# Performance work log

Measured on AMD Instinct MI355X. Metric: run time of the kernel, lower is better.

The kernel has to match this reference:

```python
"""Two layers of a hybrid diffusion / flow-matching backbone over latent tokens with an un-noised context prefix.

Inputs:
  x     (BATCH, SEQ, D_MODEL)      noisy latent tokens (flattened GRID_W-wide grid)
  c     (BATCH, D_MODEL)           per-sample conditioning (timestep + pooled condition)
  ctx   (BATCH, CTX_LEN, D_MODEL)  context tokens (prefix through the same trunk weights)
  c_ctx (D_MODEL,)                 learned constant conditioning used for context tokens
  plus per-layer parameters stacked over DEPTH.
Output: (BATCH, SEQ, D_MODEL) latent stream after the final RMSNorm.

Each layer: adaLN-modulated RMSNorm -> ONE combined input projection whose columns are split into
three parallel head groups (windowed GQA with sink + axial 2-D rotary, Conformer convolution module,
multi-scale pooling mixer) -> concatenation over groups -> ONE output projection -> gated residual;
then adaLN-modulated RMSNorm -> SwiGLU FFN -> gated residual.
"""
import jax, jax.numpy as jnp
from jax import lax

D_MODEL = 1024
BATCH = 32
SEQ = 2048
DEPTH = 2

GRID_W = 64
CTX_LEN = 256
HEAD_DIM = 64
ATTN_W = D_MODEL // 2
CONV_W = D_MODEL // 4
POOL_W = D_MODEL // 4
MIX_W = ATTN_W + CONV_W + POOL_W
ATTN_HEADS = ATTN_W // HEAD_DIM
KV_HEADS = ATTN_HEADS // 4
KV_W = KV_HEADS * HEAD_DIM
IN_W = ATTN_W + 2 * KV_W + 2 * CONV_W + POOL_W
WINDOW = 128
Q_BLOCK = 128
SPAN = Q_BLOCK + 2 * WINDOW
CONV_KERNEL = 31
POOL_WINDOWS = (2, 4, 8, 16)
POOL_GROUP = POOL_W // len(POOL_WINDOWS)
ROPE_BASE = 10000.0
D_FF = -(-8 * D_MODEL // (3 * 256)) * 256
EPS = 1e-6
NEG = -1e30


def rms_norm(x, g):
    xf = x.astype(jnp.float32)
    y = xf * lax.rsqrt(jnp.mean(xf * xf, axis=-1, keepdims=True) + EPS)
    return (y * g.astype(jnp.float32)).astype(x.dtype)


def axial_rope_tables(n, dtype):
    rows = n // GRID_W
    row = jnp.repeat(jnp.arange(rows), GRID_W).astype(jnp.float32)
    col = jnp.tile(jnp.arange(GRID_W), rows).astype(jnp.float32)
    half = HEAD_DIM // 2
    inv = ROPE_BASE ** (-jnp.arange(0, half, 2, dtype=jnp.float32) / half)
    ar = row[:, None] * inv
    ac = col[:, None] * inv
    ang = jnp.concatenate([ar, ar, ac, ac], axis=-1)
    return jnp.cos(ang).astype(dtype), jnp.sin(ang).astype(dtype)


def apply_rope(x, cos, sin):
    xr = x.reshape(*x.shape[:-1], 2, 2, HEAD_DIM // 4)
    rot = jnp.stack([-xr[..., 1, :], xr[..., 0, :]], axis=-2).reshape(x.shape)
    return x * cos[:, None, :] + rot * sin[:, None, :]


def split_in(u):
    b, n, _ = u.shape
    q, k, v, cu, pu = jnp.split(
        u, [ATTN_W, ATTN_W + KV_W, ATTN_W + 2 * KV_W, ATTN_W + 2 * KV_W + 2 * CONV_W], axis=-1)
    return (q.reshape(b, n, ATTN_HEADS, HEAD_DIM), k.reshape(b, n, KV_HEADS, HEAD_DIM),
            v.reshape(b, n, KV_HEADS, HEAD_DIM), cu, pu)


def window_attention(q, k, v, k_ctx, v_ctx, sink):
    """Latent queries: one softmax over [sink, all context keys, latent keys within +-WINDOW].
    q (B,n,H,hd) k,v (B,n,KV,hd) k_ctx,v_ctx (B,L,KV,hd) sink (H,) -> (B,n,H*hd)"""
    b, n, h, hd = q.shape
    kvh = k.shape[2]
    grp = h // kvh
    n_ctx = k_ctx.shape[1]
    nb = n // Q_BLOCK
    scale = HEAD_DIM ** -0.5
    pad = ((0, 0), (WINDOW, WINDOW), (0, 0), (0, 0))
    k_pad = jnp.pad(k, pad)
    v_pad = jnp.pad(v, pad)
    sink_b = jnp.broadcast_to(sink.astype(jnp.float32).reshape(1, kvh, grp, 1, 1), (b, kvh, grp, Q_BLOCK, 1))

    def one_block(i):
        start = i * Q_BLOCK
        qb = lax.dynamic_slice_in_dim(q, start, Q_BLOCK, axis=1).reshape(b, Q_BLOCK, kvh, grp, hd)
        kb = lax.dynamic_slice_in_dim(k_pad, start, SPAN, axis=1)
        vb = lax.dynamic_slice_in_dim(v_pad, start, SPAN, axis=1)
        qpos = start + jnp.arange(Q_BLOCK)
        kpos = start - WINDOW + jnp.arange(SPAN)
        valid = ((jnp.abs(qpos[:, None] - kpos[None, :]) <= WINDOW)
                 & (kpos >= 0)[None, :] & (kpos < n)[None, :])
        s_loc = jnp.einsum('bqkgd,bjkd->bkgqj', qb, kb).astype(jnp.float32) * scale
        s_loc = jnp.where(valid, s_loc, NEG)
        s_ctx = jnp.einsum('bqkgd,bckd->bkgqc', qb, k_ctx).astype(jnp.float32) * scale
        p = jax.nn.softmax(jnp.concatenate([sink_b, s_ctx, s_loc], axis=-1), axis=-1).astype(v.dtype)
        o = (jnp.einsum('bkgqc,bckd->bqkgd', p[..., 1:1 + n_ctx], v_ctx)
             + jnp.einsum('bkgqj,bjkd->bqkgd', p[..., 1 + n_ctx:], vb))
        return o.reshape(b, Q_BLOCK, h * hd)

    o = lax.map(one_block, jnp.arange(nb))
    return jnp.moveaxis(o, 0, 1).reshape(b, n, h * hd)


def context_attention(qc, kc, vc, sink):
    """Context queries attend to all context keys (no position, no window) plus the sink."""
    b, n_ctx, h, hd = qc.shape
    kvh = kc.shape[2]
    grp = h // kvh
    qg = qc.reshape(b, n_ctx, kvh, grp, hd)
    s = jnp.einsum('bqkgd,bckd->bkgqc', qg, kc).astype(jnp.float32) * (HEAD_DIM ** -0.5)
    sink_b = jnp.broadcast_to(sink.astype(jnp.float32).reshape(1, kvh, grp, 1, 1), (b, kvh, grp, n_ctx, 1))
    p = jax.nn.softmax(jnp.concatenate([sink_b, s], axis=-1), axis=-1).astype(vc.dtype)
    o = jnp.einsum('bkgqc,bckd->bqkgd', p[..., 1:], vc)
    return o.reshape(b, n_ctx, h * hd)


def conv_module(u, dw, dw_b, ln_g, ln_b):
    """Conformer conv module up to the final pointwise map: GLU -> centred depthwise conv -> LayerNorm -> swish.
    u (B,n,2*CONV_W) -> (B,n,CONV_W); the final pointwise projection is the conv rows of w_out."""
    a, g = jnp.split(u, 2, axis=-1)
    h = a * jax.nn.sigmoid(g)
    h = lax.conv_general_dilated(
        h, dw[:, None, :], window_strides=(1,),
        padding=[(CONV_KERNEL // 2, CONV_KERNEL // 2)],
        dimension_numbers=('NWC', 'WIO', 'NWC'), feature_group_count=CONV_W) + dw_b
    hf = h.astype(jnp.float32)
    mu = jnp.mean(hf, axis=-1, keepdims=True)
    var = jnp.mean(jnp.square(hf - mu), axis=-1, keepdims=True)
    hn = (hf - mu) * lax.rsqrt(var + EPS) * ln_g.astype(jnp.float32) + ln_b.astype(jnp.float32)
    return jax.nn.silu(hn).astype(u.dtype)


def pool_mixer(p, w, scale):
    """Multi-scale centred mean pooling minus identity (cumulative-sum form), per-group linear, per-channel scale.
    p (B,n,POOL_W) -> (B,n,POOL_W)"""
    b, n, ch = p.shape
    t = jnp.arange(n)
    pf = p.astype(jnp.float32).reshape(b, n, len(POOL_WINDOWS), POOL_GROUP)
    cs = jnp.pad(jnp.cumsum(pf, axis=1), ((0, 0), (1, 0), (0, 0), (0, 0)))
    outs = []
    for gi, win in enumerate(POOL_WINDOWS):
        lo = jnp.maximum(t - win // 2, 0)
        hi = jnp.minimum(t + win - 1 - win // 2, n - 1)
        cg = cs[:, :, gi]
        mean = (cg[:, hi + 1] - cg[:, lo]) / (hi - lo + 1).astype(jnp.float32)[None, :, None]
        outs.append(mean - pf[:, :, gi])
    y = jnp.stack(outs, axis=2).astype(p.dtype)
    y = jnp.einsum('bsgc,gcd->bsgd', y, w).reshape(b, n, ch)
    return y * scale


def mixer_output(attn, cu, pu, w_out, dw, dw_b, ln_g, ln_b, pw, ps):
    conv = conv_module(cu, dw, dw_b, ln_g, ln_b)
    pool = pool_mixer(pu, pw, ps)
    return jnp.concatenate([attn, conv, pool], axis=-1) @ w_out


def swiglu(h, w_in, w_out):
    g, u = jnp.split(h @ w_in, 2, axis=-1)
    return (jax.nn.silu(g) * u) @ w_out


def setup_inputs(seed: int = 0) -> dict:
    key = jax.random.key(seed)
    ks = jax.random.split(key, 24)
    f32 = jnp.float32
    nrm = lambda k, shape, s: jax.random.normal(k, shape, f32) * s
    return {
        "x": nrm(ks[0], (BATCH, SEQ, D_MODEL), 1.0),
        "c": nrm(ks[1], (BATCH, D_MODEL), 1.0),
        "ctx": nrm(ks[2], (BATCH, CTX_LEN, D_MODEL), 1.0),
        "c_ctx": nrm(ks[3], (D_MODEL,), 1.0),
        "w_mod": nrm(ks[4], (DEPTH, D_MODEL, 6 * D_MODEL), 0.5 * D_MODEL ** -0.5),
        "b_mod": nrm(ks[5], (DEPTH, 6 * D_MODEL), 0.01),
        "norm1_g": 1.0 + nrm(ks[6], (DEPTH, D_MODEL), 0.05),
        "norm2_g": 1.0 + nrm(ks[7], (DEPTH, D_MODEL), 0.05),
        "w_in": nrm(ks[8], (DEPTH, D_MODEL, IN_W), D_MODEL ** -0.5),
        "conv_dw": nrm(ks[9], (DEPTH, CONV_KERNEL, CONV_W), CONV_KERNEL ** -0.5),
        "conv_dw_b": nrm(ks[10], (DEPTH, CONV_W), 0.01),
        "conv_ln_g": 1.0 + nrm(ks[11], (DEPTH, CONV_W), 0.05),
        "conv_ln_b": nrm(ks[12], (DEPTH, CONV_W), 0.01),
        "attn_sink": nrm(ks[13], (DEPTH, ATTN_HEADS), 0.5),
        "pool_w": nrm(ks[14], (DEPTH, len(POOL_WINDOWS), POOL_GROUP, POOL_GROUP), POOL_GROUP ** -0.5),
        "pool_scale": 1.0 + nrm(ks[15], (DEPTH, POOL_W), 0.05),
        "w_out": nrm(ks[16], (DEPTH, MIX_W, D_MODEL), MIX_W ** -0.5),
        "w_ffn_in": nrm(ks[17], (DEPTH, D_MODEL, 2 * D_FF), D_MODEL ** -0.5),
        "w_ffn_out": nrm(ks[18], (DEPTH, D_FF, D_MODEL), D_FF ** -0.5),
        "final_g": 1.0 + nrm(ks[19], (D_MODEL,), 0.05),
    }


def reference(x, c, ctx, c_ctx, w_mod, b_mod, norm1_g, norm2_g, w_in, conv_dw, conv_dw_b,
              conv_ln_g, conv_ln_b, attn_sink, pool_w, pool_scale, w_out, w_ffn_in, w_ffn_out, final_g):
    b, n, _ = x.shape
    n_ctx = ctx.shape[1]
    cos, sin = axial_rope_tables(n, x.dtype)
    cx = ctx
    for l in range(DEPTH):
        last = l == DEPTH - 1
        m = (jax.nn.silu(c) @ w_mod[l] + b_mod[l])[:, None, :]
        sh1, sc1, g1, sh2, sc2, g2 = jnp.split(m, 6, axis=-1)
        mc = jax.nn.silu(c_ctx) @ w_mod[l] + b_mod[l]
        csh1, csc1, cg1, csh2, csc2, cg2 = jnp.split(mc, 6)

        hl = rms_norm(x, norm1_g[l]) * (1.0 + sc1) + sh1
        hc = rms_norm(cx, norm1_g[l]) * (1.0 + csc1) + csh1
        q, k, v, cu, pu = split_in(hl @ w_in[l])
        if last:
            kvc = hc @ w_in[l][:, ATTN_W:ATTN_W + 2 * KV_W]
            kc, vc = [t.reshape(b, n_ctx, KV_HEADS, HEAD_DIM) for t in jnp.split(kvc, 2, axis=-1)]
        else:
            qc, kc, vc, cuc, puc = split_in(hc @ w_in[l])
        q = apply_rope(q, cos, sin)
        k = apply_rope(k, cos, sin)
        attn = window_attention(q, k, v, kc, vc, attn_sink[l])
        x = x + g1 * mixer_output(attn, cu, pu, w_out[l], conv_dw[l], conv_dw_b[l],
                                  conv_ln_g[l], conv_ln_b[l], pool_w[l], pool_scale[l])
        if not last:
            attn_c = context_attention(qc, kc, vc, attn_sink[l])
            cx = cx + cg1 * mixer_output(attn_c, cuc, puc, w_out[l], conv_dw[l], conv_dw_b[l],
                                         conv_ln_g[l], conv_ln_b[l], pool_w[l], pool_scale[l])

        x = x + g2 * swiglu(rms_norm(x, norm2_g[l]) * (1.0 + sc2) + sh2, w_ffn_in[l], w_ffn_out[l])
        if not last:
            cx = cx + cg2 * swiglu(rms_norm(cx, norm2_g[l]) * (1.0 + csc2) + csh2, w_ffn_in[l], w_ffn_out[l])
    return rms_norm(x, final_g)
```

## Files before the change

kernel.hip:

```cpp
#include <hip/hip_runtime.h>
#include <hip/hip_cooperative_groups.h>
#include <cstdio>
#include <cstdint>
namespace cg = cooperative_groups;
namespace pg8 {
#define PG8_LAS __attribute__((address_space(3)))
typedef unsigned short bf16_t;
typedef short bf16x8 __attribute__((ext_vector_type(8)));
typedef float f32x4 __attribute__((ext_vector_type(4)));
typedef unsigned u32x4 __attribute__((ext_vector_type(4)));
constexpr int BM = 256, BK = 64, HALF = 128, HTB = HALF * BK * 2  , STAGE_BYTES = 8 * HTB, NXCD = 8, WGM = 8;

__host__ __device__ __forceinline__ int lds_byte(int r, int c) { const int st = (r >> 4) * 2 + (c >> 5), rr = r & 15, cc = c & 31, ob = rr * 64 + cc * 2; return st * 1024 + (ob ^ (((ob >> 9) & 1) << 5)); }
__host__ __device__ __forceinline__ void stage_rc(int b, int& R, int& C) { const int st = b / 1024, sb = b % 1024, swz = sb ^ (((sb >> 9) & 1) << 5); R = (st >> 1) * 16 + swz / 64; C = (st & 1) * 32 + (swz % 64) / 2; }
__host__ __device__ __forceinline__ int perm32(int rho) { const int n = rho >> 4, i = rho & 15; return 8 * (i >> 2) + 4 * n + (i & 3); }

struct Unit { int pm, pn; };
struct Gemm { const bf16_t* A; const bf16_t* Bt; int M, N, K; };

struct StaticOrder {
    int nM, nN, nwg, G, c;
    __host__ __device__ void init(int M, int N, int G_, int c_) { nM = M / BM; nN = N / BM; nwg = nM * nN; G = G_; c = c_; }
    __host__ __device__ bool next(int i, Unit& u) const {
        const long L = (long)i * G + c; if (L >= nwg) return false;
// ... 155 lines not shown
        PG8_WAIT_V(2); PG8_BAR;
        PG8_STAGE(PG8_SB(1, 0), cB + kstep, voffB); PG8_STAGE(PG8_SA(1, 0), cA + kstep, voffA); PG8_STAGE(PG8_SB(1, 1), cB + hstep + kstep, voffB);
        PG8_WAIT_V(6); PG8_BAR;
    } else {
        PG8_STAGE(PG8_SB(0, 0), cB, voffB); PG8_STAGE(PG8_SA(0, 0), cA, voffA); PG8_STAGE(PG8_SB(0, 1), cB + hstep, voffB); PG8_STAGE(PG8_SA(0, 1), cA + hstep, voffA);
        if (wr == 1) PG8_BAR;
        PG8_WAIT_V(4); PG8_BAR;
        PG8_STAGE(PG8_SB(1, 0), cB + kstep, voffB); PG8_STAGE(PG8_SA(1, 0), cA + kstep, voffA); PG8_STAGE(PG8_SB(1, 1), cB + hstep + kstep, voffB);
        PG8_WAIT_V(6); PG8_BAR;
    }
    for (;;) {
        const bool has_next = S.next(ui + 1, nxt);
        const char* nA = has_next ? (const char*)g.A + (size_t)nxt.pm * tstep : cA; const char* nB = has_next ? (const char*)g.Bt + (size_t)nxt.pn * tstep : cB;
        for (int t = 0; t < nt; t += 2) {
            const bool last = (t == nt - 2);
            const char* a1 = cA + (size_t)(t + 1) * kstep;
            const char* a2 = last ? nA : cA + (size_t)(t + 2) * kstep; const char* b2 = last ? nB : cB + (size_t)(t + 2) * kstep;
            const char* a3 = a2 + kstep; const char* b3 = b2 + kstep;
            if (last && has_next) S.a_ready(nxt);
            if constexpr (SP2) {
            PG8_LDB(B0, 0, 0); PG8_LDB(B1, 0, 1); PG8_SCHED; PG8_LDA(At, 0, 0); PG8_STAGE(PG8_SA(1, 1), a1 + hstep, voffA);
            PG8_WAIT_V(8); PG8_WAIT_L(0); PG8_BAR; PG8_MMA(0, 0, At, B0); PG8_MMA(0, 1, At, B1); PG8_BAR; PG8_SCHED;
            PG8_LDA(At, 0, 1); PG8_STAGE(PG8_SB(0, 0), b2, voffB); PG8_STAGE(PG8_SB(0, 1), b2 + hstep, voffB); PG8_STAGE(PG8_SA(0, 0), a2, voffA);
            PG8_WAIT_V(8); PG8_WAIT_L(0); PG8_BAR; PG8_MMA(1, 0, At, B0); PG8_MMA(1, 1, At, B1); PG8_BAR; PG8_SCHED;
            PG8_LDB(B0, 1, 0); PG8_LDB(B1, 1, 1); PG8_SCHED; PG8_LDA(At, 1, 0); PG8_STAGE(PG8_SA(0, 1), a2 + hstep, voffA);
            PG8_WAIT_V(8); PG8_WAIT_L(0); PG8_BAR; PG8_MMA(0, 0, At, B0); PG8_MMA(0, 1, At, B1); PG8_BAR; PG8_SCHED;
            PG8_LDA(At, 1, 1); PG8_STAGE(PG8_SB(1, 0), b3, voffB); PG8_STAGE(PG8_SB(1, 1), b3 + hstep, voffB); PG8_STAGE(PG8_SA(1, 0), a3, voffA);
            PG8_WAIT_V(8); PG8_WAIT_L(0); PG8_BAR; PG8_MMA(1, 0, At, B0); PG8_MMA(1, 1, At, B1); PG8_BAR; PG8_SCHED;
            } else {
            PG8_LDB(B0, 0, 0); PG8_SCHED; PG8_LDA(At, 0, 0); PG8_STAGE(PG8_SA(1, 1), a1 + hstep, voffA);
            PG8_WAIT_L(8); PG8_BAR; PG8_WAIT_L(0); PG8_MMA(0, 0, At, B0); PG8_BAR; PG8_SCHED;
            PG8_LDB(B1, 0, 1); PG8_STAGE(PG8_SB(0, 0), b2, voffB);
            PG8_BAR; PG8_WAIT_L(0); PG8_MMA(0, 1, At, B1); PG8_BAR;
            PG8_LDA(At, 0, 1); PG8_STAGE(PG8_SA(0, 0), a2, voffA);
            PG8_BAR; PG8_WAIT_L(0); PG8_MMA(1, 0, At, B0); PG8_BAR; PG8_SCHED;
            PG8_STAGE(PG8_SB(0, 1), b2 + hstep, voffB);
            PG8_WAIT_V(6); PG8_BAR; PG8_MMA(1, 1, At, B1); PG8_BAR;
            PG8_LDB(B0, 1, 0); PG8_SCHED; PG8_LDA(At, 1, 0); PG8_STAGE(PG8_SA(0, 1), a2 + hstep, voffA);
            PG8_WAIT_L(8); PG8_BAR; PG8_WAIT_L(0); PG8_MMA(0, 0, At, B0); PG8_BAR; PG8_SCHED;
            PG8_LDB(B1, 1, 1); PG8_STAGE(PG8_SB(1, 0), b3, voffB);
            PG8_BAR; PG8_WAIT_L(0); PG8_MMA(0, 1, At, B1); PG8_BAR;
            PG8_LDA(At, 1, 1); PG8_STAGE(PG8_SA(1, 0), a3, voffA);
            PG8_BAR; PG8_WAIT_L(0); PG8_MMA(1, 0, At, B0); PG8_BAR; PG8_SCHED;
            PG8_STAGE(PG8_SB(1, 1), b3 + hstep, voffB);
            PG8_WAIT_V(6); PG8_BAR; PG8_MMA(1, 1, At, B1); PG8_BAR;
            }
        }
        if constexpr (ALIGN_EPI) { if (wr == 0) PG8_BAR; }
        if constexpr (!Epi::AFTER_DRAIN) { E(acc, cur, wr, wc, fr, fq); S.done(cur); }
        if (!has_next) break;
#pragma unroll
        for (int a = 0; a < 2; ++a)
#pragma unroll
            for (int b = 0; b < 2; ++b)
#pragma unroll
                for (int m = 0; m < 4; ++m)
#pragma unroll
                    for (int n = 0; n < 2; ++n) acc[a][b][m][n] = (f32x4){0.f, 0.f, 0.f, 0.f};
        cur = nxt; cA = nA; cB = nB; ++ui;
        if constexpr (ALIGN_EPI) { if (wr == 1) PG8_BAR; }
    }
    PG8_WAIT_V(0);
    if constexpr (!ALIGN_EPI) { if (wr == 0) PG8_BAR; }
    PG8_BAR;
    if constexpr (Epi::AFTER_DRAIN) { E.fused(acc, cur, wr, wc, fr, fq, lds, wid, lane); S.done(cur); }
#undef PG8_SA
#undef PG8_SB
#undef PG8_STAGE
#undef PG8_LDA
#undef PG8_LDB
#undef PG8_MMA
#undef PG8_WAIT_V
#undef PG8_WAIT_L
#undef PG8_BAR
#undef PG8_SCHED
}
}

constexpr int DM = 1024, NBATCH = 32, SEQ = 2048, NCTX = 256;
constexpr int ML = NBATCH * SEQ, MC = NBATCH * NCTX, MT = ML + MC;
constexpr int INW = 1536, DFF = 2816, NMOD = 6144;
constexpr float EPS = 1e-6f;
constexpr int NWAVES = 8;
#ifndef MK_SPLIT
#define MK_SPLIT 0
#endif

constexpr size_t MiB = 1u << 20;
constexpr size_t WS_ROPE = 1 * MiB, WS_MOD = 2 * MiB, WS_AMOD = 4 * MiB, WS_WMODT = 8 * MiB, WS_WINT = 32 * MiB, WS_WOUTT = 38 * MiB, WS_WF1T = 42 * MiB, WS_WF2T = 64 * MiB;
constexpr size_t WS_XS = 80 * MiB, WS_H = 368 * MiB, WS_U = 512 * MiB, WS_CAT = 728 * MiB, WS_ACT = 512 * MiB, WS_END = 908 * MiB;
static_assert(WS_XS + (size_t)MT * DM * 4 <= WS_H && WS_H + (size_t)MT * DM * 2 <= WS_U && WS_U + (size_t)MT * INW * 2 <= WS_CAT && WS_CAT + (size_t)MT * DM * 2 <= WS_END && WS_ACT + (size_t)MT * DFF * 2 <= WS_END, "ws map");
static_assert(WS_WF2T + (size_t)2 * DM * DFF * 2 <= WS_XS && WS_WF1T + (size_t)2 * 2 * DFF * DM * 2 <= WS_WF2T && WS_WMODT + (size_t)2 * NMOD * DM * 2 <= WS_WINT, "ws map (weights)");

constexpr int RING_BYTES = 131072, LDS_BYTES = 147456;

#define LAS __attribute__((address_space(3)))
typedef unsigned short bf16;
typedef unsigned v4u __attribute__((ext_vector_type(4)));
typedef unsigned v2u __attribute__((ext_vector_type(2)));
typedef float f32x4 __attribute__((ext_vector_type(4)));
typedef float f32x16 __attribute__((ext_vector_type(16)));
typedef short bf16x8 __attribute__((ext_vector_type(8)));
typedef float f32x2_t __attribute__((ext_vector_type(2)));
typedef __bf16 bf16x2_t __attribute__((ext_vector_type(2)));
__device__ __forceinline__ unsigned pk2(float lo, float hi) { f32x2_t v = {lo, hi}; bf16x2_t b = __builtin_convertvector(v, bf16x2_t); return __builtin_bit_cast(unsigned, b); }
__device__ __forceinline__ float bflo(unsigned w) { return __uint_as_float(w << 16); }
__device__ __forceinline__ float bfhi(unsigned w) { return __uint_as_float(w & 0xffff0000u); }
__device__ __forceinline__ float wave_sum(float v) {
#pragma unroll
    for (int o = 1; o < 64; o <<= 1) v += __shfl_xor(v, o);
    return v;
}
__device__ __forceinline__ float silu_f(float v) { return v / (1.0f + __expf(-v)); }

struct Params {
    const float *x, *c, *ctx, *c_ctx, *w_mod, *b_mod, *n1g, *n2g, *w_in, *cdw, *cdwb, *clng, *clnb, *sink, *poolw, *pools, *w_out, *wf1, *wf2, *fing;
    float* out; unsigned char* ws;
    int ph_lo, ph_hi;
};

__device__ __forceinline__ void tr_item(const float* W, int ldw, bf16* WT, int ldt, int k0, int n0, int drow0, LAS float* scr, int lane) {
#pragma unroll 8
    for (int i = 0; i < 32; ++i) { const int kk = 2 * i + (lane >> 5); scr[kk * 33 + (lane & 31)] = W[(size_t)(k0 + kk) * ldw + n0 + (lane & 31)]; }
    asm volatile("s_waitcnt lgkmcnt(0)" ::: "memory");
    const int c = lane & 7;
#pragma unroll
    for (int j = 0; j < 4; ++j) { const int n = (lane >> 3) + 8 * j; const LAS float* s = scr + (8 * c) * 33 + n;
        v4u o; o.x = pk2(s[0 * 33], s[1 * 33]); o.y = pk2(s[2 * 33], s[3 * 33]); o.z = pk2(s[4 * 33], s[5 * 33]); o.w = pk2(s[6 * 33], s[7 * 33]);
        *(v4u*)(WT + (size_t)(drow0 + n) * ldt + k0 + 8 * c) = o; }
    asm volatile("s_waitcnt lgkmcnt(0)" ::: "memory");
}
__device__ __forceinline__ void fold_item(const float* wout, const float* pw, const float* ps, bf16* WoutT, int g, int nc, int lane) {
    const int n = nc * 64 + lane;
    float w[64];
#pragma unroll
    for (int d = 0; d < 64; ++d) w[d] = wout[(size_t)(768 + 64 * g + d) * 1024 + n] * ps[64 * g + d];
    const float* pg = pw + (size_t)g * 4096;
    for (int c8 = 0; c8 < 8; ++c8) {
        float a[8];
#pragma unroll
        for (int cc = 0; cc < 8; ++cc) { const float* pr = pg + (c8 * 8 + cc) * 64; float s = 0.f;
#pragma unroll
            for (int d = 0; d < 64; ++d) s = fmaf(pr[d], w[d], s);
            a[cc] = s; }
        v4u o; o.x = pk2(a[0], a[1]); o.y = pk2(a[2], a[3]); o.z = pk2(a[4], a[5]); o.w = pk2(a[6], a[7]);
        *(v4u*)(WoutT + (size_t)n * 1024 + 768 + 64 * g + c8 * 8) = o;
    }
}

__device__ __forceinline__ void phase_p0a(const Params& P, LAS unsigned char* lds, int G, int tid, int wave, int lane) {
    unsigned char* ws = P.ws;
    LAS float* scr = (LAS float*)(lds + wave * 16384);
    const int gw = blockIdx.x * NWAVES + wave, NGW = G * NWAVES;
    bf16* WmodT = (bf16*)(ws + WS_WMODT);
    for (int it = gw; it < 2 * 3072; it += NGW) { const int l = it / 3072, r = it % 3072, kb = r / 192, nb = r % 192;
        tr_item(P.w_mod + (size_t)l * 1024 * NMOD, NMOD, WmodT, 1024, 64 * kb, 32 * nb, l * NMOD + 32 * nb, scr, lane); }
    const int gt = blockIdx.x * 512 + tid, GT = G * 512;
    bf16* Amod = (bf16*)(ws + WS_AMOD);
    for (int i = gt; i < 256 * 128; i += GT) { const int row = i >> 7, c8 = (i & 127) * 8; v4u o = {0u, 0u, 0u, 0u};
        if (row < 33) { const float* s = (row < 32 ? P.c + (size_t)row * 1024 : P.c_ctx) + c8; const f32x4 a = *(const f32x4*)s, b = *(const f32x4*)(s + 4);
            o.x = pk2(silu_f(a[0]), silu_f(a[1])); o.y = pk2(silu_f(a[2]), silu_f(a[3])); o.z = pk2(silu_f(b[0]), silu_f(b[1])); o.w = pk2(silu_f(b[2]), silu_f(b[3])); }
        *(v4u*)(Amod + (size_t)row * 1024 + c8) = o; }
    float* rope = (float*)(ws + WS_ROPE);
    if (gt < 1024) { const int p = gt >> 4, i = gt & 15; const float inv = powf(10000.0f, -(float)(2 * i) / 32.0f); const float ang = (float)p * inv; float sn, cs; sincosf(ang, &sn, &cs); rope[gt] = cs; rope[1024 + gt] = sn; }
}
__device__ __forceinline__ void phase_p0b_convert(const Params& P, LAS unsigned char* lds, int G, int wave, int lane) {
    unsigned char* ws = P.ws;
    LAS float* scr = (LAS float*)(lds + wave * 16384);
    const int gw = ((int)blockIdx.x - 48) * NWAVES + wave, NGW = (G - 48) * NWAVES;
    constexpr int I_IN = 16 * 48, I_OUT = 12 * 32, I_F1 = 16 * 176, I_F2 = 44 * 32, I_FOLD = 64, I_L = I_IN + I_OUT + I_F1 + I_F2 + I_FOLD;
    for (int it = gw; it < 2 * I_L; it += NGW) {
// ... 115 lines not shown
        pf[0] = (v4u){pk2(s0[0], s0[1]), pk2(s0[2], s0[3]), pk2(s0[4], s0[5]), pk2(s0[6], s0[7])};
        pf[1] = (v4u){pk2(s0[8], s0[9]), pk2(s0[10], s0[11]), pk2(s0[12], s0[13]), pk2(s0[14], s0[15])};
        pf[2] = (v4u){pk2(s1[0], s1[1]), pk2(s1[2], s1[3]), pk2(s1[4], s1[5]), pk2(s1[6], s1[7])};
        pf[3] = (v4u){pk2(s1[8], s1[9]), pk2(s1[10], s1[11]), pk2(s1[12], s1[13]), pk2(s1[14], s1[15])};
#pragma unroll
        for (int s4 = 0; s4 < 4; ++s4) {
            const bf16x8 v0 = *(const LAS bf16x8*)(vb + 32 * s4), v1 = *(const LAS bf16x8*)(vb + 32 * KV_STRIDE + 32 * s4);
            o0 = MFMA32(v0, __builtin_bit_cast(bf16x8, pf[s4]), o0); o1 = MFMA32(v1, __builtin_bit_cast(bf16x8, pf[s4]), o1);
        }
        if (t + 1 < nt) STORE_TILE(buf ^ 1);
        __syncthreads();
    }
#undef TILE_ROW
#undef LOAD_TILE
#undef STORE_TILE
    const float lt = l_run + __shfl_xor(l_run, 32), inv = 1.0f / lt;
    bf16* op = CAT + (size_t)(qrow0 + qi) * DM + head * 64 + 4 * h;
#pragma unroll
    for (int g4 = 0; g4 < 4; ++g4) {
        v2u w0, w1;
        w0.x = pk2(o0[4 * g4] * inv, o0[4 * g4 + 1] * inv); w0.y = pk2(o0[4 * g4 + 2] * inv, o0[4 * g4 + 3] * inv);
        w1.x = pk2(o1[4 * g4] * inv, o1[4 * g4 + 1] * inv); w1.y = pk2(o1[4 * g4 + 2] * inv, o1[4 * g4 + 3] * inv);
        *(v2u*)(op + 8 * g4) = w0; *(v2u*)(op + 32 + 8 * g4) = w1;
    }
}

__device__ __forceinline__ void convpool_unit(LAS unsigned char* lds, const bf16* U, bf16* CAT, const float* dw, const float* dwb, const float* lng, const float* lnb, int cv, int tid, int wave, int lane) {
    const int row0 = cv * 32; const bool latent = row0 < ML;
    const int seq0 = latent ? (row0 & ~(SEQ - 1)) : ML + ((row0 - ML) & ~(NCTX - 1)); const int slen = latent ? SEQ : NCTX;
    LAS float* hbuf = (LAS float*)lds;
    LAS float* cbuf = (LAS float*)(lds + 62 * 256 * 4);
    __syncthreads();
    { const int ch = tid & 31;
#pragma unroll
      for (int pss = 0; pss < 4; ++pss) { const int rr = pss * 16 + (tid >> 5); if (rr < 62) { const int grow = row0 - 15 + rr;
          f32x4 h0 = {0.f, 0.f, 0.f, 0.f}, h1 = h0;
          if (grow >= seq0 && grow < seq0 + slen) { const bf16* up = U + (size_t)grow * INW + 768 + 8 * ch; const v4u a = *(const v4u*)up, g = *(const v4u*)(up + 256);
#define GLU(A, Gv) ((A) / (1.0f + __expf(-(Gv))))
              h0[0] = GLU(bflo(a.x), bflo(g.x)); h0[1] = GLU(bfhi(a.x), bfhi(g.x)); h0[2] = GLU(bflo(a.y), bflo(g.y)); h0[3] = GLU(bfhi(a.y), bfhi(g.y));
              h1[0] = GLU(bflo(a.z), bflo(g.z)); h1[1] = GLU(bfhi(a.z), bfhi(g.z)); h1[2] = GLU(bflo(a.w), bflo(g.w)); h1[3] = GLU(bfhi(a.w), bfhi(g.w));
#undef GLU
          }
          *(LAS f32x4*)(hbuf + rr * 256 + 8 * ch) = h0; *(LAS f32x4*)(hbuf + rr * 256 + 8 * ch + 4) = h1; } } }
    __syncthreads();
    { const int c = tid & 255, half = tid >> 8;
      float hv[46];
#pragma unroll
      for (int i = 0; i < 46; ++i) hv[i] = hbuf[(half * 16 + i) * 256 + c];
      float acc[16]; const float bias = dwb[c];
#pragma unroll
      for (int o = 0; o < 16; ++o) acc[o] = bias;
#pragma unroll
      for (int j = 0; j < 31; ++j) { const float w = dw[j * 256 + c];
#pragma unroll
          for (int o = 0; o < 16; ++o) acc[o] = fmaf(w, hv[o + j], acc[o]); }
#pragma unroll
      for (int o = 0; o < 16; ++o) cbuf[(half * 16 + o) * 256 + c] = acc[o]; }
    __syncthreads();
    { const f32x4 g = *(const f32x4*)(lng + 4 * lane), bb = *(const f32x4*)(lnb + 4 * lane);
#pragma unroll
      for (int i = 0; i < 4; ++i) { const int r = wave * 4 + i; const f32x4 v = *(const LAS f32x4*)(cbuf + r * 256 + 4 * lane);
          const float mu = wave_sum((v.x + v.y) + (v.z + v.w)) * (1.f / 256.f); const f32x4 d = v - mu;
          const float var = wave_sum((d.x * d.x + d.y * d.y) + (d.z * d.z + d.w * d.w)) * (1.f / 256.f);
          const f32x4 hn = d * rsqrtf(var + EPS) * g + bb;
          v2u o; o.x = pk2(silu_f(hn.x), silu_f(hn.y)); o.y = pk2(silu_f(hn.z), silu_f(hn.w));
          *(v2u*)(CAT + (size_t)(row0 + r) * DM + 512 + 4 * lane) = o; } }
    { const int ch = tid & 31, gi = ch >> 3, win = 2 << gi;
#pragma unroll
      for (int pss = 0; pss < 2; ++pss) { const int row = row0 + pss * 16 + (tid >> 5); const int t = row - seq0;
          int lo = t - (win >> 1); lo = lo < 0 ? 0 : lo; int hi = t + win - 1 - (win >> 1); hi = hi > slen - 1 ? slen - 1 : hi;
          float s[8];
#pragma unroll
          for (int e = 0; e < 8; ++e) s[e] = 0.f;
          const bf16* up = U + (size_t)seq0 * INW + 1280 + 8 * ch;
          for (int r = lo; r <= hi; ++r) { const v4u a = *(const v4u*)(up + (size_t)r * INW);
              s[0] += bflo(a.x); s[1] += bfhi(a.x); s[2] += bflo(a.y); s[3] += bfhi(a.y); s[4] += bflo(a.z); s[5] += bfhi(a.z); s[6] += bflo(a.w); s[7] += bfhi(a.w); }
          const float rc = 1.0f / (float)(hi - lo + 1);
          const v4u x = *(const v4u*)(up + (size_t)t * INW);
          v4u o; o.x = pk2(s[0] * rc - bflo(x.x), s[1] * rc - bfhi(x.x)); o.y = pk2(s[2] * rc - bflo(x.y), s[3] * rc - bfhi(x.y));
          o.z = pk2(s[4] * rc - bflo(x.z), s[5] * rc - bfhi(x.z)); o.w = pk2(s[6] * rc - bflo(x.w), s[7] * rc - bfhi(x.w));
          *(v4u*)(CAT + (size_t)row * DM + 768 + 8 * ch) = o; } }
}

__global__ void __launch_bounds__(NWAVES * 64, 2) fwd_megakernel(Params P) {
    extern __shared__ __attribute__((aligned(16))) unsigned char lds_raw[];
    LAS unsigned char* lds = (LAS unsigned char*)lds_raw;
    cg::grid_group grid = cg::this_grid();
    const int G = gridDim.x;
#define FRESH_TID() int tid = threadIdx.x; asm volatile("" : "+v"(tid)); const int lane = tid & 63, wave = __builtin_amdgcn_readfirstlane(tid >> 6); (void)lane; (void)wave
    unsigned char* ws = P.ws;
    float* rope = (float*)(ws + WS_ROPE); float* modb = (float*)(ws + WS_MOD);
    bf16* Amod = (bf16*)(ws + WS_AMOD); bf16* WmodT = (bf16*)(ws + WS_WMODT);
    float* XS = (float*)(ws + WS_XS); bf16* H = (bf16*)(ws + WS_H); bf16* U = (bf16*)(ws + WS_U); bf16* CAT = (bf16*)(ws + WS_CAT); bf16* ACT = (bf16*)(ws + WS_ACT);
    const int lo = P.ph_lo, hi = P.ph_hi;
    int ph = 0;
#define IN_PH() (lo <= ph && ph < hi)
#define SEAM() do { if (!MK_SPLIT) grid.sync(); ++ph; } while (0)

    if (IN_PH()) { FRESH_TID(); phase_p0a(P, lds, G, tid, wave, lane); }
    SEAM();
    if (IN_PH()) {
        if (blockIdx.x < 48) { pg8::Gemm g{Amod, WmodT, 256, 2 * NMOD, DM}; pg8::SchedMod S{(int)blockIdx.x}; pg8::EpiMod E{modb, P.b_mod};
            pg8::gemm_phase<pg8::EpiMod, pg8::SchedMod, false, true>(lds, g, S, E); }
        else { FRESH_TID(); phase_p0b_convert(P, lds, G, wave, lane); }
    }
    SEAM();
#pragma unroll 1
    for (int l = 0; l < 2; ++l) {
        const bool last = (l == 1);
        const float* mod_l = modb + l * NMOD;
        const float* srcL = (l == 0) ? P.x : XS; const float* srcC = (l == 0) ? P.ctx : XS + (size_t)ML * DM;
        const int Mff = last ? ML : MT;
        if (IN_PH()) { FRESH_TID(); phase_norm(srcL, srcC, H, P.n1g + l * DM, mod_l + 0 * 1024, mod_l + 1 * 1024, MT, G, wave, lane); }
        SEAM();
        if (IN_PH()) { pg8::Gemm g{H, (const bf16*)(ws + WS_WINT) + (size_t)l * INW * DM, MT, INW, DM}; pg8::StaticOrder S; S.init(MT, INW, G, (int)blockIdx.x); pg8::EpiInProj E{U, rope};
            pg8::gemm_phase<pg8::EpiInProj, pg8::StaticOrder, true, true>(lds, g, S, E); }
        SEAM();
        if (IN_PH()) {
            FRESH_TID(); const int NA = last ? 2048 : 2304, NCV = last ? (ML / 32) : (MT / 32);
            for (int u = blockIdx.x; u < NA; u += G) attn_unit(lds, U, CAT, P.sink + l * 8, u, tid, wave, lane);
            for (int u = blockIdx.x; u < NCV; u += G) convpool_unit(lds, U, CAT, P.cdw + l * 31 * 256, P.cdwb + l * 256, P.clng + l * 256, P.clnb + l * 256, u, tid, wave, lane);
        }
        SEAM();
        if (IN_PH()) { pg8::Gemm g{CAT, (const bf16*)(ws + WS_WOUTT) + (size_t)l * DM * DM, Mff, DM, DM}; pg8::StaticOrder S; S.init(Mff, DM, G, (int)blockIdx.x); pg8::EpiResid E{srcL, srcC, XS, mod_l + 2 * 1024};
            pg8::gemm_phase<pg8::EpiResid, pg8::StaticOrder, true, true>(lds, g, S, E); }
        SEAM();
        if (IN_PH()) { FRESH_TID(); phase_norm(XS, XS + (size_t)ML * DM, H, P.n2g + l * DM, mod_l + 3 * 1024, mod_l + 4 * 1024, Mff, G, wave, lane); }
        SEAM();
        if (IN_PH()) { pg8::Gemm g{H, (const bf16*)(ws + WS_WF1T) + (size_t)l * 2 * DFF * DM, Mff, 2 * DFF, DM}; pg8::StaticOrder S; S.init(Mff, 2 * DFF, G, (int)blockIdx.x); pg8::EpiSwiGLU E{ACT};
            pg8::gemm_phase<pg8::EpiSwiGLU, pg8::StaticOrder, true, true>(lds, g, S, E); }
        SEAM();
        if (IN_PH()) { pg8::Gemm g{ACT, (const bf16*)(ws + WS_WF2T) + (size_t)l * DM * DFF, Mff, DM, DFF}; pg8::StaticOrder S; S.init(Mff, DM, G, (int)blockIdx.x); pg8::EpiResid E{XS, XS + (size_t)ML * DM, XS, mod_l + 5 * 1024};
            pg8::gemm_phase<pg8::EpiResid, pg8::StaticOrder, true, true>(lds, g, S, E); }
        SEAM();
    }
    if (IN_PH()) { FRESH_TID(); phase_final(XS, P.out, P.fing, G, wave, lane); }
#undef IN_PH
#undef SEAM
}
constexpr int N_PHASES = 2 + 2 * 7 + 1;

extern "C" void kernel_launch(void* const* d_in, const int* in_sizes, int n_in, void* d_out, int out_size, void* d_ws, size_t ws_size, hipStream_t stream) {
    static int grid = 0;
    if (grid == 0) {
        if (n_in != 20 || ws_size < WS_END) { fprintf(stderr, "kernel_launch: unexpected n_in %d or ws_size %zu (need %zu)\n", n_in, ws_size, (size_t)WS_END); grid = -1; return; }
        int dev = 0, cus = 0, per_cu = 0;
        hipGetDevice(&dev); hipDeviceGetAttribute(&cus, hipDeviceAttributeMultiprocessorCount, dev);
        if (hipFuncSetAttribute((const void*)fwd_megakernel, hipFuncAttributeMaxDynamicSharedMemorySize, LDS_BYTES) != hipSuccess) { fprintf(stderr, "kernel_launch: hipFuncSetAttribute failed\n"); grid = -1; return; }
        if (hipOccupancyMaxActiveBlocksPerMultiprocessor(&per_cu, (const void*)fwd_megakernel, NWAVES * 64, LDS_BYTES) != hipSuccess || per_cu < 1) { fprintf(stderr, "kernel_launch: occupancy query says %d\n", per_cu); per_cu = 1; }
        (void)hipGetLastError();
        grid = cus * per_cu;
        if (grid > 256) grid = 256;
        fprintf(stderr, "kernel_launch: grid %d (cus %d, per_cu %d)\n", grid, cus, per_cu);
    }
    if (grid < 0) return;
    Params p{};
    const float** pp = (const float**)&p;
    for (int i = 0; i < 20; ++i) pp[i] = (const float*)d_in[i];
    p.out = (float*)d_out; p.ws = (unsigned char*)d_ws;
#if MK_SPLIT
    for (int k = 0; k < N_PHASES; ++k) { p.ph_lo = k; p.ph_hi = k + 1; hipLaunchKernelGGL(fwd_megakernel, dim3(grid), dim3(NWAVES * 64), LDS_BYTES, stream, p); }
#else
    p.ph_lo = 0; p.ph_hi = N_PHASES;
    void* args[] = {&p};
    hipError_t e = hipLaunchCooperativeKernel((const void*)fwd_megakernel, dim3(grid), dim3(NWAVES * 64), args, LDS_BYTES, stream);
    if (e != hipSuccess) fprintf(stderr, "kernel_launch: cooperative launch failed: %s (grid %d)\n", hipGetErrorString(e), grid);
#endif
}
```

Before: 4.877 ms.

## Replace cooperative grid.sync with hierarchical per-XCD atomic barrier

Replaces the cooperative-groups grid barrier at every phase seam after the first with a custom two-level barrier. Blocks first arrive on a counter for their own XCD, and the last arrival on each XCD joins a top-level counter. Spinning uses relaxed agent-scope atomics with sleep, plus a timeout escape. The aim is to cut barrier latency and cross-die atomic traffic across the many seams, at the cost of a memset of the control words before each launch and a risk of subtle correctness problems in the hand-rolled memory ordering. It also adds compile-time repeat macros, which default to 1, for per-phase timing experiments.

```diff
diff --git a/kernel.hip b/kernel.hip
--- a/kernel.hip
+++ b/kernel.hip
@@ -261,11 +261,27 @@
 constexpr int INW = 1536, DFF = 2816, NMOD = 6144;
 constexpr float EPS = 1e-6f;
 constexpr int NWAVES = 8;
+#ifndef REP_P0
+#define REP_P0 1
+#endif
+#ifndef REP_MIX
+#define REP_MIX 1
+#endif
+#ifndef REP_NORM
+#define REP_NORM 1
+#endif
+#ifndef REP_G3
+#define REP_G3 1
+#endif
+#ifndef REP_G1
+#define REP_G1 1
+#endif
 #ifndef MK_SPLIT
 #define MK_SPLIT 0
 #endif
 
 constexpr size_t MiB = 1u << 20;
+constexpr size_t WS_CTL = 0, CTL_ZERO_BYTES = 65536;
 constexpr size_t WS_ROPE = 1 * MiB, WS_MOD = 2 * MiB, WS_AMOD = 4 * MiB, WS_WMODT = 8 * MiB, WS_WINT = 32 * MiB, WS_WOUTT = 38 * MiB, WS_WF1T = 42 * MiB, WS_WF2T = 64 * MiB;
 constexpr size_t WS_XS = 80 * MiB, WS_H = 368 * MiB, WS_U = 512 * MiB, WS_CAT = 728 * MiB, WS_ACT = 512 * MiB, WS_END = 908 * MiB;
 static_assert(WS_XS + (size_t)MT * DM * 4 <= WS_H && WS_H + (size_t)MT * DM * 2 <= WS_U && WS_U + (size_t)MT * INW * 2 <= WS_CAT && WS_CAT + (size_t)MT * DM * 2 <= WS_END && WS_ACT + (size_t)MT * DFF * 2 <= WS_END, "ws map");
@@ -547,10 +563,83 @@
           *(v4u*)(CAT + (size_t)row * DM + 768 + 8 * ch) = o; } }
 }
 
+#define RLX_AGENT __ATOMIC_RELAXED, __HIP_MEMORY_SCOPE_AGENT
+#define XB_TMO      128
+#define XB_XCNT(j)  (256  + 64 * (j))
+#define XB_XSUB(j)  (1280 + 64 * (j))
+#define XB_XGEN(j)  (2304 + 64 * (j))
+#define XB_TOP      3328
+#define XB_TOPGEN   3392
+#define XCD_BAR_WORDS 3456
+#define XB_SPIN_CAP (1u << 18)
+
+__device__ __forceinline__ unsigned xb_ld(unsigned* p)              { return __hip_atomic_load(p, __ATOMIC_RELAXED, __HIP_MEMORY_SCOPE_AGENT); }
+__device__ __forceinline__ unsigned xb_add(unsigned* p, unsigned v) { return __hip_atomic_fetch_add(p, v, __ATOMIC_RELAXED, __HIP_MEMORY_SCOPE_AGENT); }
+__device__ __forceinline__ unsigned xb_xcc_id() { return (unsigned)__builtin_amdgcn_s_getreg((3 << 11) | 20) & 0xFu; }
+#define XB_SPIN(cond, bar) do { unsigned _sp = 0; while (cond) { __builtin_amdgcn_s_sleep(1); \
+    if ((++_sp & 255u) == 0u) { if (xb_ld(&(bar)[XB_TMO])) break; if (_sp > XB_SPIN_CAP) { atomicAdd(&(bar)[XB_TMO], 1u); break; } } } } while (0)
+
+struct XcdBarrier {
+    unsigned* bar; unsigned x;
+    volatile LAS unsigned* st;
+};
+
+__device__ __forceinline__ XcdBarrier xcd_barrier_post(unsigned* bar, volatile LAS unsigned* st) {
+    XcdBarrier b; b.bar = bar; b.x = xb_xcc_id(); b.st = st;
+    if (threadIdx.x == 0) (void)xb_add(&bar[XB_XCNT(b.x)], 1u);
+    return b;
+}
+__device__ __forceinline__ void xcd_barrier_complete(unsigned* bar, unsigned x, unsigned& nloc, unsigned& nx) {
+    const unsigned G = gridDim.x * gridDim.y * gridDim.z;
+    unsigned sum, cnt, mine, sp = 0u;
+    for (;;) {
+        sum = 0u; cnt = 0u; mine = 0u;
+#pragma unroll
+        for (unsigned j = 0; j < 16; ++j) { const unsigned c = xb_ld(&bar[XB_XCNT(j)]); sum += c; cnt += (c > 0u) ? 1u : 0u; mine = (j == x) ? c : mine; }
+        if (sum == G) break;
+        __builtin_amdgcn_s_sleep(1);
+        if ((++sp & 255u) == 0u) { if (xb_ld(&bar[XB_TMO])) break; if (sp > XB_SPIN_CAP) { atomicAdd(&bar[XB_TMO], 1u); break; } }
+    }
+    nloc = mine > 0u ? mine : 1u; nx = cnt > 0u ? cnt : 1u;
+}
+
+__device__ __forceinline__ void xcd_barrier(const XcdBarrier& b) {
+    asm volatile("s_waitcnt vmcnt(0)" ::: "memory");
+    __syncthreads();
+    if (threadIdx.x == 0) {
+        unsigned* bar = b.bar;
+        __builtin_amdgcn_s_waitcnt(0);
+        unsigned nloc = b.st[0], nx = b.st[1];
+        if (nloc == 0u) { xcd_barrier_complete(bar, b.x, nloc, nx); b.st[0] = nloc; b.st[1] = nx; }
+        const unsigned old = xb_add(&bar[XB_XSUB(b.x)], 1u);
+        const unsigned gen = old / nloc;
+        if (old + 1u == (gen + 1u) * nloc) {
+            __builtin_amdgcn_fence(__ATOMIC_RELEASE, "agent");
+            asm volatile("s_waitcnt vmcnt(0)" ::: "memory");
+            const unsigned og = xb_add(&bar[XB_TOP], 1u);
+            const unsigned tg = og / nx;
+            if (og + 1u == (tg + 1u) * nx) xb_add(&bar[XB_TOPGEN], 1u);
+            else XB_SPIN(xb_ld(&bar[XB_TOPGEN]) == tg, bar);
+            __builtin_amdgcn_fence(__ATOMIC_ACQUIRE, "agent");
+            xb_add(&bar[XB_XGEN(b.x)], 1u);
+            asm volatile("s_waitcnt vmcnt(0)" ::: "memory");
+        } else {
+            XB_SPIN(xb_ld(&bar[XB_XGEN(b.x)]) == gen, bar);
+            __builtin_amdgcn_fence(__ATOMIC_ACQUIRE, "agent");
+            asm volatile("s_waitcnt vmcnt(0)" ::: "memory");
+        }
+    }
+    __syncthreads();
+}
+
 __global__ void __launch_bounds__(NWAVES * 64, 2) fwd_megakernel(Params P) {
     extern __shared__ __attribute__((aligned(16))) unsigned char lds_raw[];
     LAS unsigned char* lds = (LAS unsigned char*)lds_raw;
     cg::grid_group grid = cg::this_grid();
+    volatile LAS unsigned* MISC = (volatile LAS unsigned*)(lds + RING_BYTES);
+    if (threadIdx.x < 64) MISC[threadIdx.x] = 0u;
+    __syncthreads();
+    XcdBarrier bar = xcd_barrier_post((unsigned*)(P.ws + WS_CTL), MISC + 8);
     const int G = gridDim.x;
 #define FRESH_TID() int tid = threadIdx.x; asm volatile("" : "+v"(tid)); const int lane = tid & 63, wave = __builtin_amdgcn_readfirstlane(tid >> 6); (void)lane; (void)wave
     unsigned char* ws = P.ws;
@@ -560,11 +649,11 @@
     const int lo = P.ph_lo, hi = P.ph_hi;
     int ph = 0;
 #define IN_PH() (lo <= ph && ph < hi)
-#define SEAM() do { if (!MK_SPLIT) grid.sync(); ++ph; } while (0)
-
-    if (IN_PH()) { FRESH_TID(); phase_p0a(P, lds, G, tid, wave, lane); }
+#define SEAM() do { if (!MK_SPLIT) { if (ph == 0) grid.sync(); else xcd_barrier(bar); } ++ph; } while (0)
+
+    if (IN_PH()) for (int rep = 0; rep < REP_P0; ++rep) { FRESH_TID(); phase_p0a(P, lds, G, tid, wave, lane); }
     SEAM();
-    if (IN_PH()) {
+    if (IN_PH()) for (int rep = 0; rep < REP_P0; ++rep) {
         if (blockIdx.x < 48) { pg8::Gemm g{Amod, WmodT, 256, 2 * NMOD, DM}; pg8::SchedMod S{(int)blockIdx.x}; pg8::EpiMod E{modb, P.b_mod};
             pg8::gemm_phase<pg8::EpiMod, pg8::SchedMod, false, true>(lds, g, S, E); }
         else { FRESH_TID(); phase_p0b_convert(P, lds, G, wave, lane); }
@@ -576,12 +665,12 @@
         const float* mod_l = modb + l * NMOD;
         const float* srcL = (l == 0) ? P.x : XS; const float* srcC = (l == 0) ? P.ctx : XS + (size_t)ML * DM;
         const int Mff = last ? ML : MT;
-        if (IN_PH()) { FRESH_TID(); phase_norm(srcL, srcC, H, P.n1g + l * DM, mod_l + 0 * 1024, mod_l + 1 * 1024, MT, G, wave, lane); }
+        if (IN_PH()) for (int rep = 0; rep < REP_NORM; ++rep) { FRESH_TID(); phase_norm(srcL, srcC, H, P.n1g + l * DM, mod_l + 0 * 1024, mod_l + 1 * 1024, MT, G, wave, lane); }
         SEAM();
-        if (IN_PH()) { pg8::Gemm g{H, (const bf16*)(ws + WS_WINT) + (size_t)l * INW * DM, MT, INW, DM}; pg8::StaticOrder S; S.init(MT, INW, G, (int)blockIdx.x); pg8::EpiInProj E{U, rope};
+        if (IN_PH()) for (int rep = 0; rep < REP_G1; ++rep) { pg8::Gemm g{H, (const bf16*)(ws + WS_WINT) + (size_t)l * INW * DM, MT, INW, DM}; pg8::StaticOrder S; S.init(MT, INW, G, (int)blockIdx.x); pg8::EpiInProj E{U, rope};
             pg8::gemm_phase<pg8::EpiInProj, pg8::StaticOrder, true, true>(lds, g, S, E); }
         SEAM();
-        if (IN_PH()) {
+        if (IN_PH()) for (int rep = 0; rep < REP_MIX; ++rep) {
             FRESH_TID(); const int NA = last ? 2048 : 2304, NCV = last ? (ML / 32) : (MT / 32);
             for (int u = blockIdx.x; u < NA; u += G) attn_unit(lds, U, CAT, P.sink + l * 8, u, tid, wave, lane);
             for (int u = blockIdx.x; u < NCV; u += G) convpool_unit(lds, U, CAT, P.cdw + l * 31 * 256, P.cdwb + l * 256, P.clng + l * 256, P.clnb + l * 256, u, tid, wave, lane);
@@ -590,16 +679,16 @@
         if (IN_PH()) { pg8::Gemm g{CAT, (const bf16*)(ws + WS_WOUTT) + (size_t)l * DM * DM, Mff, DM, DM}; pg8::StaticOrder S; S.init(Mff, DM, G, (int)blockIdx.x); pg8::EpiResid E{srcL, srcC, XS, mod_l + 2 * 1024};
             pg8::gemm_phase<pg8::EpiResid, pg8::StaticOrder, true, true>(lds, g, S, E); }
         SEAM();
-        if (IN_PH()) { FRESH_TID(); phase_norm(XS, XS + (size_t)ML * DM, H, P.n2g + l * DM, mod_l + 3 * 1024, mod_l + 4 * 1024, Mff, G, wave, lane); }
+        if (IN_PH()) for (int rep = 0; rep < REP_NORM; ++rep) { FRESH_TID(); phase_norm(XS, XS + (size_t)ML * DM, H, P.n2g + l * DM, mod_l + 3 * 1024, mod_l + 4 * 1024, Mff, G, wave, lane); }
         SEAM();
-        if (IN_PH()) { pg8::Gemm g{H, (const bf16*)(ws + WS_WF1T) + (size_t)l * 2 * DFF * DM, Mff, 2 * DFF, DM}; pg8::StaticOrder S; S.init(Mff, 2 * DFF, G, (int)blockIdx.x); pg8::EpiSwiGLU E{ACT};
+        if (IN_PH()) for (int rep = 0; rep < REP_G3; ++rep) { pg8::Gemm g{H, (const bf16*)(ws + WS_WF1T) + (size_t)l * 2 * DFF * DM, Mff, 2 * DFF, DM}; pg8::StaticOrder S; S.init(Mff, 2 * DFF, G, (int)blockIdx.x); pg8::EpiSwiGLU E{ACT};
             pg8::gemm_phase<pg8::EpiSwiGLU, pg8::StaticOrder, true, true>(lds, g, S, E); }
         SEAM();
         if (IN_PH()) { pg8::Gemm g{ACT, (const bf16*)(ws + WS_WF2T) + (size_t)l * DM * DFF, Mff, DM, DFF}; pg8::StaticOrder S; S.init(Mff, DM, G, (int)blockIdx.x); pg8::EpiResid E{XS, XS + (size_t)ML * DM, XS, mod_l + 5 * 1024};
             pg8::gemm_phase<pg8::EpiResid, pg8::StaticOrder, true, true>(lds, g, S, E); }
         SEAM();
     }
-    if (IN_PH()) { FRESH_TID(); phase_final(XS, P.out, P.fing, G, wave, lane); }
+    if (IN_PH()) for (int rep = 0; rep < REP_NORM; ++rep) { FRESH_TID(); phase_final(XS, P.out, P.fing, G, wave, lane); }
 #undef IN_PH
 #undef SEAM
 }
@@ -619,6 +708,7 @@
         fprintf(stderr, "kernel_launch: grid %d (cus %d, per_cu %d)\n", grid, cus, per_cu);
     }
     if (grid < 0) return;
+    if (hipMemsetAsync((char*)d_ws + WS_CTL, 0, CTL_ZERO_BYTES, stream) != hipSuccess) { fprintf(stderr, "kernel_launch: memset failed\n"); return; }
     Params p{};
     const float** pp = (const float**)&p;
     for (int i = 0; i < 20; ++i) pp[i] = (const float*)d_in[i];
```

Measured after the change: 4.666 ms. 1.05x faster.
